# Performance work log

Hardware: AMD Instinct MI355X
Metric: run time of the kernel (lower is better)

## Reference

```python
import jax, jax.numpy as jnp
from jax import lax

D_MODEL = 1024
BATCH = 16
SEQ = 256
DEPTH = 2
DEC_BATCH = 2
DEC_SEQ = 2048

GRID_W = 64
N_EVEN = (DEPTH + 1) // 2
N_ODD = DEPTH // 2
N_DIR = 2
CONV_W = D_MODEL
CONV_TAPS = 3
WKV_W = D_MODEL
WKV_HEAD_DIM = 64
WKV_HEADS = WKV_W // WKV_HEAD_DIM
DECAY_RANK = 64
ICLR_RANK = 64
GN_EPS = 64e-5
GLA_HEADS = 4
GLA_DK_TOTAL = D_MODEL // 2
GLA_DV_TOTAL = D_MODEL
GLA_DK = GLA_DK_TOTAL // GLA_HEADS
GLA_DV = GLA_DV_TOTAL // GLA_HEADS
GLA_GATE_RANK = 16
GLA_GATE_NORM = 16.0
GLA_CHUNK = 64
EVEN_IN = 4 * CONV_W + 4 * WKV_W
ODD_IN = 2 * GLA_DK_TOTAL + 2 * GLA_DV_TOTAL
EVEN_SPLITS = [CONV_W, 2 * CONV_W, 3 * CONV_W, 4 * CONV_W, 4 * CONV_W + WKV_W, 4 * CONV_W + 2 * WKV_W, 4 * CONV_W + 3 * WKV_W]
ODD_SPLITS = [GLA_DK_TOTAL, 2 * GLA_DK_TOTAL, 2 * GLA_DK_TOTAL + GLA_DV_TOTAL]
NORM_EPS = 1e-6


def _rmsnorm(x, g):
    xf = x.astype(jnp.float32)
    y = xf * lax.rsqrt(jnp.mean(xf * xf, axis=-1, keepdims=True) + NORM_EPS)
    return (y * g.astype(jnp.float32)).astype(x.dtype)


def _short_conv(u, w, row_len):
    b, t, ch = u.shape
    ug = u.reshape(b, t // row_len, row_len, ch)
    up = jnp.pad(ug, ((0, 0), (0, 0), (1, 1), (0, 0)))
    y = w[0] * up[:, :, :-2] + w[1] * up[:, :, 1:-1] + w[2] * up[:, :, 2:]
    return y.reshape(b, t, ch)


def _orient(xf, xb):
    return jnp.stack([xf, jnp.flip(xb, axis=1)], axis=0)


def _unorient(o):
    return o[0] + jnp.flip(o[1], axis=1)


def _wkv7_scan(r, w, k, kk, a, v, s0):
    def step(s, inp):
        r_t, w_t, k_t, kk_t, a_t, v_t = inp
        s_kk = jnp.einsum('zbhvk,zbhk->zbhv', s, kk_t)
        s = (s * w_t[..., None, :] - s_kk[..., :, None] * (kk_t * a_t)[..., None, :]
             + v_t[..., :, None] * k_t[..., None, :])
        return s, jnp.einsum('zbhvk,zbhk->zbhv', s, r_t)
    xs = tuple(jnp.moveaxis(z, 2, 0) for z in (r, w, k, kk, a, v))
    s_fin, o = lax.scan(step, s0, xs)
    return jnp.moveaxis(o, 0, 2), s_fin


def _gla_chunk_scan(q, k, v, g, s0):
    z, b, t, h, _ = q.shape
    n = t // GLA_CHUNK

    def chunks(x):
        return x.reshape(z, b, n, GLA_CHUNK, h, x.shape[-1]).transpose(2, 0, 1, 4, 3, 5)

    mask = jnp.tril(jnp.ones((GLA_CHUNK, GLA_CHUNK), dtype=bool))

    def step(s, inp):
        q_c, k_c, v_c, g_c = inp
        bc = jnp.cumsum(g_c, axis=-2)
        b_last = bc[..., -1:, :]
        qe = q_c * jnp.exp(bc)
        ke = k_c * jnp.exp(-bc)
        att = jnp.where(mask, jnp.einsum('zbhid,zbhjd->zbhij', qe, ke), 0.0)
        o = jnp.einsum('zbhij,zbhje->zbhie', att, v_c) + jnp.einsum('zbhid,zbhde->zbhie', qe, s)
        s = (jnp.exp(b_last)[..., 0, :, None] * s
             + jnp.einsum('zbhjd,zbhje->zbhde', k_c * jnp.exp(b_last - bc), v_c))
        return s, o

    s_fin, o = lax.scan(step, s0, (chunks(q), chunks(k), chunks(v), chunks(g)))
    o = o.transpose(1, 2, 0, 4, 3, 5).reshape(z, b, t, h, v.shape[-1])
    return o, s_fin


def _mixer_conv_wkv(h, s0, row_len, w_in, w_out, conv_w, w0, w1, w2, a0, a1, a2,
                    k_k, k_a, r_k, ln_w, ln_b):
    f32 = jnp.float32
    b, t, _ = h.shape
    heads = lambda z: z.reshape(z.shape[:-1] + (WKV_HEADS, WKV_HEAD_DIM))
    u, gb, gc, zc, r, k, v, zw = jnp.split(h @ w_in, EVEN_SPLITS, axis=-1)
    o_conv = jax.nn.silu(zc) * gb * _short_conv(gc * u, conv_w, row_len)
    hf = h.astype(f32)
    w_raw = w0[:, None, None, :] + jnp.einsum('zbtr,zrc->zbtc', jnp.tanh(jnp.einsum('btd,zdr->zbtr', hf, w1)), w2)
    decay = jnp.exp(-jnp.exp(-jax.nn.softplus(-w_raw) - 0.5))
    iclr = jax.nn.sigmoid(a0[:, None, None, :] + jnp.einsum('zbtr,zrc->zbtc', jnp.einsum('btd,zdr->zbtr', hf, a1), a2))
    rf, kf, vf = r.astype(f32), k.astype(f32), v.astype(f32)
    kk = heads(kf * k_k)
    kk = kk / jnp.maximum(jnp.sqrt(jnp.sum(kk * kk, axis=-1, keepdims=True)), 1e-12)
    k_mod = heads(kf[None] * (1.0 + (iclr - 1.0) * k_a))
    decay_h, iclr_h = heads(decay), heads(iclr)
    rh, vh = heads(rf), heads(vf)
    o, s_fin = _wkv7_scan(_orient(rh, rh), _orient(decay_h[0], decay_h[1]), _orient(k_mod[0], k_mod[1]),
                          _orient(kk, kk), _orient(iclr_h[0], iclr_h[1]), _orient(vh, vh), s0.astype(f32))
    o = _unorient(o)
    mu = jnp.mean(o, axis=-1, keepdims=True)
    var = jnp.mean(jnp.square(o - mu), axis=-1, keepdims=True)
    gn = ((o - mu) * lax.rsqrt(var + GN_EPS)).reshape(b, t, WKV_W) * ln_w + ln_b
    bonus = jnp.sum(rh[None] * k_mod * r_k, axis=(0, -1))[..., None] * vh
    o_wkv = (gn + bonus.reshape(b, t, WKV_W)) * jax.nn.silu(zw.astype(f32))
    y = jnp.concatenate([o_conv, o_wkv.astype(h.dtype)], axis=-1) @ w_out
    return y, s_fin


def _mixer_gla(h, s0, w_in, w_out, gk1, gk2, gk_b, g_norm):
    f32 = jnp.float32
    b, t, _ = h.shape
    kh = lambda z: z.reshape(z.shape[:-1] + (GLA_HEADS, GLA_DK))
    vhd = lambda z: z.reshape(z.shape[:-1] + (GLA_HEADS, GLA_DV))
    q, k, v, zg = jnp.split(h @ w_in, ODD_SPLITS, axis=-1)
    hf = h.astype(f32)
    g = jax.nn.log_sigmoid(jnp.einsum('zbtr,zrc->zbtc', jnp.einsum('btd,zdr->zbtr', hf, gk1), gk2)
                           + gk_b[:, None, None, :]) / GLA_GATE_NORM
    g = kh(g)
    qh = kh(q.astype(f32) * GLA_DK ** -0.5)
    khh = kh(k.astype(f32))
    vh = vhd(v.astype(f32))
    o, s_fin = _gla_chunk_scan(_orient(qh, qh), _orient(khh, khh), _orient(vh, vh),
                               _orient(g[0], g[1]), s0.astype(f32))
    o = _unorient(o)
    o = o * lax.rsqrt(jnp.mean(o * o, axis=-1, keepdims=True) + NORM_EPS) * g_norm
    o = o.reshape(b, t, GLA_DV_TOTAL) * jax.nn.silu(zg.astype(f32))
    return o.astype(h.dtype) @ w_out, s_fin


def _trunk(x, cvec, s_wkv, s_gla, row_len, norm_g, ada_w, ada_b, final_g, even, odd):
    f32 = jnp.float32
    new_wkv, new_gla = [], []
    cf = jax.nn.silu(cvec.astype(f32))
    for l in range(DEPTH):
        mod = cf @ ada_w[l].astype(f32) + ada_b[l].astype(f32)
        shift, scale, gate = jnp.split(mod[:, None, :], 3, axis=-1)
        h = (_rmsnorm(x, norm_g[l]).astype(f32) * (1.0 + scale) + shift).astype(x.dtype)
        i = l // 2
        if l % 2 == 0:
            y, s = _mixer_conv_wkv(h, jnp.swapaxes(s_wkv[:, i], 0, 1), row_len, *[p[i] for p in even])
            new_wkv.append(jnp.swapaxes(s, 0, 1))
        else:
            y, s = _mixer_gla(h, jnp.swapaxes(s_gla[:, i], 0, 1), *[p[i] for p in odd])
            new_gla.append(jnp.swapaxes(s, 0, 1))
        x = (x.astype(f32) + gate * y.astype(f32)).astype(x.dtype)
    return _rmsnorm(x, final_g), jnp.stack(new_wkv, axis=1), jnp.stack(new_gla, axis=1)


def setup_inputs(seed: int = 0) -> dict:
    key = jax.random.key(seed)
    ks = iter(jax.random.split(key, 40))
    f32 = jnp.float32
    nrm = lambda shape, s: jax.random.normal(next(ks), shape, f32) * s
    D = D_MODEL
    return {
        'x_prompt': nrm((BATCH, SEQ, D), 1.0),
        'x_sample': nrm((DEC_BATCH, DEC_SEQ, D), 1.0),
        'state_wkv': nrm((DEC_BATCH, N_EVEN, N_DIR, WKV_HEADS, WKV_HEAD_DIM, WKV_HEAD_DIM), 0.3),
        'state_gla': nrm((DEC_BATCH, N_ODD, N_DIR, GLA_HEADS, GLA_DK, GLA_DV), 0.3),
        'c': nrm((DEC_BATCH, D), 1.0),
        'c_ctx': nrm((D,), 1.0),
        'norm_g': 1.0 + nrm((DEPTH, D), 0.02),
        'ada_w': nrm((DEPTH, D, 3 * D), 0.5 * D ** -0.5),
        'ada_b': nrm((DEPTH, 3 * D), 0.01),
        'final_g': 1.0 + nrm((D,), 0.02),
        'e_w_in': nrm((N_EVEN, D, EVEN_IN), D ** -0.5),
        'e_w_out': nrm((N_EVEN, CONV_W + WKV_W, D), (CONV_W + WKV_W) ** -0.5),
        'conv_w': nrm((N_EVEN, CONV_TAPS, CONV_W), 0.5),
        'wkv_w0': jax.random.uniform(next(ks), (N_EVEN, N_DIR, WKV_W), f32, -6.0, 1.0),
        'wkv_w1': nrm((N_EVEN, N_DIR, D, DECAY_RANK), D ** -0.5),
        'wkv_w2': nrm((N_EVEN, N_DIR, DECAY_RANK, WKV_W), 0.1 * DECAY_RANK ** -0.5),
        'wkv_a0': nrm((N_EVEN, N_DIR, WKV_W), 0.5),
        'wkv_a1': nrm((N_EVEN, N_DIR, D, ICLR_RANK), D ** -0.5),
        'wkv_a2': nrm((N_EVEN, N_DIR, ICLR_RANK, WKV_W), 0.1 * ICLR_RANK ** -0.5),
        'wkv_k_k': 0.85 + nrm((N_EVEN, WKV_W), 0.1),
        'wkv_k_a': 1.0 + nrm((N_EVEN, WKV_W), 0.1),
        'wkv_r_k': nrm((N_EVEN, WKV_HEADS, WKV_HEAD_DIM), 0.1),
        'wkv_ln_w': 1.0 + nrm((N_EVEN, WKV_W), 0.02),
        'wkv_ln_b': nrm((N_EVEN, WKV_W), 0.01),
        'o_w_in': nrm((N_ODD, D, ODD_IN), D ** -0.5),
        'o_w_out': nrm((N_ODD, GLA_DV_TOTAL, D), GLA_DV_TOTAL ** -0.5),
        'gla_gk1': nrm((N_ODD, N_DIR, D, GLA_GATE_RANK), D ** -0.5),
        'gla_gk2': nrm((N_ODD, N_DIR, GLA_GATE_RANK, GLA_DK_TOTAL), GLA_GATE_RANK ** -0.5),
        'gla_gk_b': nrm((N_ODD, N_DIR, GLA_DK_TOTAL), 0.5),
        'gla_g_norm': 1.0 + nrm((N_ODD, GLA_DV), 0.02),
    }


def reference(x_prompt, x_sample, state_wkv, state_gla, c, c_ctx, norm_g, ada_w, ada_b, final_g,
              e_w_in, e_w_out, conv_w, wkv_w0, wkv_w1, wkv_w2, wkv_a0, wkv_a1, wkv_a2,
              wkv_k_k, wkv_k_a, wkv_r_k, wkv_ln_w, wkv_ln_b,
              o_w_in, o_w_out, gla_gk1, gla_gk2, gla_gk_b, gla_g_norm):
    even = (e_w_in, e_w_out, conv_w, wkv_w0, wkv_w1, wkv_w2, wkv_a0, wkv_a1, wkv_a2,
            wkv_k_k, wkv_k_a, wkv_r_k, wkv_ln_w, wkv_ln_b)
    odd = (o_w_in, o_w_out, gla_gk1, gla_gk2, gla_gk_b, gla_g_norm)
    n_ctx_req, ctx_len = x_prompt.shape[0], x_prompt.shape[1]
    zero_wkv = jnp.zeros((n_ctx_req,) + state_wkv.shape[1:], jnp.float32)
    zero_gla = jnp.zeros((n_ctx_req,) + state_gla.shape[1:], jnp.float32)
    y_prompt, new_state_wkv, new_state_gla = _trunk(x_prompt, c_ctx[None, :], zero_wkv, zero_gla, ctx_len,
                                                    norm_g, ada_w, ada_b, final_g, even, odd)
    y_sample, _, _ = _trunk(x_sample, c, state_wkv, state_gla, GRID_W,
                            norm_g, ada_w, ada_b, final_g, even, odd)
    return (y_prompt, y_sample, new_state_wkv, new_state_gla)
```

## Files before the change

### kernel.hip

```cpp
#include <hip/hip_runtime.h>
#include <hip/hip_cooperative_groups.h>
#include <cstdio>
namespace cg = cooperative_groups;

#define LAS __attribute__((address_space(3)))
typedef unsigned short bf16_t;
typedef short bf16x8 __attribute__((ext_vector_type(8)));
typedef float f32x4 __attribute__((ext_vector_type(4)));
typedef unsigned u32x4 __attribute__((ext_vector_type(4)));
typedef unsigned u32x2 __attribute__((ext_vector_type(2)));

#ifndef MULTI_LAUNCH
#define MULTI_LAUNCH 0
#endif

constexpr int D = 1024, NTOK = 8192, NPTOK = 4096;
constexpr int N0 = 8448;
constexpr int N1 = 3328;
constexpr int NTHR = 512;
constexpr int LDS_MAIN = 139264;
constexpr int LDS_BYTES = LDS_MAIN + 256;

constexpr size_t MB = 1024 * 1024;
constexpr size_t WS_CTL = 0x1A0000 + 14336;
// ... 232 lines not shown
            if (jc.n0 + nn < jc.N) { u32x4 o; o.x = pk2(tile[(k8 + 0) * 129 + nn], tile[(k8 + 1) * 129 + nn]); o.y = pk2(tile[(k8 + 2) * 129 + nn], tile[(k8 + 3) * 129 + nn]);
                o.z = pk2(tile[(k8 + 4) * 129 + nn], tile[(k8 + 5) * 129 + nn]); o.w = pk2(tile[(k8 + 6) * 129 + nn], tile[(k8 + 7) * 129 + nn]);
                *(u32x4*)(jc.dst + (size_t)(jc.drow0 + jc.n0 + nn) * jc.lddst + jc.k0 + k8) = o; } }
        __syncthreads();
        jc = jn;
#pragma unroll
        for (int i = 0; i < 4; ++i) cur[i] = nxt[i];
    }
}

__device__ void phase_prologue(const Params& p, float* lds) {
    const int tid = threadIdx.x;
    unsigned char* ws = p.ws;
    bf16_t* BT1 = (bf16_t*)(ws + WS_BT1);
    float* MOD = (float*)(ws + WS_MOD);
    constexpr int NGEMV = 192;
    for (int it = blockIdx.x; it < NGEMV; it += gridDim.x) {
        const int l = it / 96, j0 = (it % 96) * 32;
        float* sc = lds;
        float* red = lds + 3072;
        for (int i = tid; i < 3072; i += NTHR) { const int cnd = i >> 10, k = i & 1023; const float v = cnd == 0 ? p.in[5][k] : p.in[4][(cnd - 1) * 1024 + k]; sc[i] = silu(v); }
        __syncthreads();
        const int col = tid & 31, ksp = tid >> 5;
        float a0 = 0.f, a1 = 0.f, a2 = 0.f;
        const float* w = p.in[7] + (size_t)l * 1024 * 3072 + j0 + col;
#pragma unroll 16
        for (int k = ksp * 64; k < ksp * 64 + 64; ++k) { const float wv = w[(size_t)k * 3072]; a0 += sc[k] * wv; a1 += sc[1024 + k] * wv; a2 += sc[2048 + k] * wv; }
        red[(ksp * 3 + 0) * 32 + col] = a0; red[(ksp * 3 + 1) * 32 + col] = a1; red[(ksp * 3 + 2) * 32 + col] = a2;
        __syncthreads();
        if (tid < 96) { const int cnd = tid >> 5, cc = tid & 31; float s = 0.f; for (int q = 0; q < 16; ++q) s += red[(q * 3 + cnd) * 32 + cc];
            MOD[(l * 3 + cnd) * 3072 + j0 + cc] = s + p.in[8][l * 3072 + j0 + cc]; }
        __syncthreads();
    }
    transpose_jobs(p, lds, 0, 1088, 64);
}
__device__ void phase_late_weights(const Params& p, float* lds) {
    const int tid = threadIdx.x;
    bf16_t* BT1 = (bf16_t*)(p.ws + WS_BT1);
    transpose_jobs(p, lds, 1088, 1888, 0);
    { u32x4* z = (u32x4*)(BT1 + (size_t)3104 * 1024); const int n = 224 * 1024 * 2 / 16;
      for (int i = blockIdx.x * NTHR + tid; i < n; i += gridDim.x * NTHR) z[i] = (u32x4){0u, 0u, 0u, 0u}; }
}

__device__ void phase_h(const Params& p, int layer, float* ldsf) {
    const int tid = threadIdx.x, wave = __builtin_amdgcn_readfirstlane(tid >> 6), lane = tid & 63, fr = lane & 15, fq = lane >> 4;
    unsigned char* ws = p.ws;
    const float* MOD = (const float*)(ws + WS_MOD);
    bf16_t* H = (bf16_t*)(ws + WS_H);
    float* X1 = (float*)(ws + WS_X1);
    const bf16_t* Y = (const bf16_t*)(ws + WS_P);
    bf16_t* HL = (bf16_t*)ldsf;
    for (int tb = blockIdx.x * 32; tb < NTOK; tb += gridDim.x * 32) {
#pragma unroll 1
        for (int q = 0; q < 4; ++q) { const int tl = wave * 4 + q, tok = tb + tl;
            const float* xr = tok < NPTOK ? p.in[0] + (size_t)tok * D : p.in[1] + (size_t)(tok - NPTOK) * D;
            const int cond = tok < NPTOK ? 0 : 1 + ((tok - NPTOK) >> 11);
            f32x4 xv[4]; float ss = 0.f;
#pragma unroll
            for (int i = 0; i < 4; ++i) { const int idx = i * 256 + lane * 4; xv[i] = *(const f32x4*)(xr + idx);
                if (layer == 1) { const u32x2 pa = *(const u32x2*)(Y + (size_t)tok * D + idx), pb = *(const u32x2*)(Y + (size_t)NTOK * D + (size_t)tok * D + idx);
                    const f32x4 ya = (f32x4){bflo(pa.x), bfhi(pa.x), bflo(pa.y), bfhi(pa.y)}, yb = (f32x4){bflo(pb.x), bfhi(pb.x), bflo(pb.y), bfhi(pb.y)};
                    const f32x4 gt = *(const f32x4*)(MOD + (0 * 3 + cond) * 3072 + 2048 + idx);
                    xv[i] = xv[i] + gt * (ya + yb); *(f32x4*)(X1 + (size_t)tok * D + idx) = xv[i]; }
                ss += xv[i][0] * xv[i][0] + xv[i][1] * xv[i][1] + xv[i][2] * xv[i][2] + xv[i][3] * xv[i][3]; }
            ss = wave_sum(ss);
            const float rstd = rsqrtf(ss * (1.f / 1024.f) + 1e-6f);
#pragma unroll
            for (int i = 0; i < 4; ++i) { const int idx = i * 256 + lane * 4;
                const f32x4 g = *(const f32x4*)(p.in[6] + layer * D + idx);
                const f32x4 sh = *(const f32x4*)(MOD + (layer * 3 + cond) * 3072 + idx), sc = *(const f32x4*)(MOD + (layer * 3 + cond) * 3072 + 1024 + idx);
                f32x4 h;
#pragma unroll
                for (int j = 0; j < 4; ++j) h[j] = xv[i][j] * rstd * g[j] * (1.f + sc[j]) + sh[j];
                u32x2 w2; w2.x = pk2(h[0], h[1]); w2.y = pk2(h[2], h[3]);
                *(u32x2*)(H + (size_t)tok * D + idx) = w2;
                if (layer == 0) *(u32x2*)(HL + tl * 1032 + idx) = w2; } }
        if (layer == 0) {
            __syncthreads();
            const bf16_t* BL = (const bf16_t*)(ws + WS_BT0) + (size_t)8192 * 1024;
            bf16_t* P = (bf16_t*)(ws + WS_P);
            f32x4 acc[2][2];
#pragma unroll
            for (int mt = 0; mt < 2; ++mt)
#pragma unroll
                for (int n2 = 0; n2 < 2; ++n2) acc[mt][n2] = (f32x4){0.f, 0.f, 0.f, 0.f};
#pragma unroll 16
            for (int ks = 0; ks < 32; ++ks) {
                bf16x8 af[2], bfr[2];
#pragma unroll
                for (int mt = 0; mt < 2; ++mt) af[mt] = *(const bf16x8*)(HL + (mt * 16 + fr) * 1032 + ks * 32 + fq * 8);
#pragma unroll
                for (int n2 = 0; n2 < 2; ++n2) bfr[n2] = *(const bf16x8*)(BL + (size_t)((wave * 2 + n2) * 16 + fr) * 1024 + ks * 32 + fq * 8);
#pragma unroll
                for (int mt = 0; mt < 2; ++mt)
#pragma unroll
                    for (int n2 = 0; n2 < 2; ++n2) acc[mt][n2] = __builtin_amdgcn_mfma_f32_16x16x32_bf16(bfr[n2], af[mt], acc[mt][n2], 0, 0, 0);
            }
#pragma unroll
            for (int mt = 0; mt < 2; ++mt)
#pragma unroll
                for (int n2 = 0; n2 < 2; ++n2)
                    { u32x2 o2; o2.x = pk2(acc[mt][n2][0], acc[mt][n2][1]); o2.y = pk2(acc[mt][n2][2], acc[mt][n2][3]);
                      *(u32x2*)(P + (size_t)(tb + mt * 16 + fr) * N0 + 8192 + (wave * 2 + n2) * 16 + fq * 4) = o2; }
            __syncthreads();
        }
    }
}

__device__ __forceinline__ f32x4 mma_nt(const bf16_t* A, int lda, const bf16_t* B, int ldb, int K, f32x4 acc, int fr, int fq) {
    for (int k0 = 0; k0 < K; k0 += 32) {
        const bf16x8 a = *(const bf16x8*)(A + fr * lda + k0 + fq * 8);
        const bf16x8 b = *(const bf16x8*)(B + fr * ldb + k0 + fq * 8);
        acc = __builtin_amdgcn_mfma_f32_16x16x32_bf16(a, b, acc, 0, 0, 0);
    }
    return acc;
}
__device__ __forceinline__ bf16x8 pack8(float a0, float a1, float a2, float a3, float a4, float a5, float a6, float a7) {
    u32x4 w; w.x = pack2(a0, a1); w.y = pack2(a2, a3); w.z = pack2(a4, a5); w.w = pack2(a6, a7);
    return __builtin_bit_cast(bf16x8, w);
}
__device__ __forceinline__ float dpp_add(float v, float o) { return v + o; }
__device__ __forceinline__ float wave_sum_fast(float v) {
    v += __int_as_float(__builtin_amdgcn_update_dpp(0, __float_as_int(v), 0xB1, 0xF, 0xF, true));
    v += __int_as_float(__builtin_amdgcn_update_dpp(0, __float_as_int(v), 0x4E, 0xF, 0xF, true));
    v += __int_as_float(__builtin_amdgcn_update_dpp(0, __float_as_int(v), 0x141, 0xF, 0xF, true));
    v += __int_as_float(__builtin_amdgcn_update_dpp(0, __float_as_int(v), 0x140, 0xF, 0xF, true));
    v += __shfl_xor(v, 16, 64); v += __shfl_xor(v, 32, 64);
    return v;
}
__device__ __forceinline__ float wave_sum_dpp(float v) {
    v += __int_as_float(__builtin_amdgcn_update_dpp(0, __float_as_int(v), 0xB1, 0xF, 0xF, true));
    v += __int_as_float(__builtin_amdgcn_update_dpp(0, __float_as_int(v), 0x4E, 0xF, 0xF, true));
    v += __int_as_float(__builtin_amdgcn_update_dpp(0, __float_as_int(v), 0x141, 0xF, 0xF, true));
    v += __int_as_float(__builtin_amdgcn_update_dpp(0, __float_as_int(v), 0x140, 0xF, 0xF, true));
    v += __int_as_float(__builtin_amdgcn_update_dpp(0, __float_as_int(v), 0x142, 0xA, 0xF, false));
    v += __int_as_float(__builtin_amdgcn_update_dpp(0, __float_as_int(v), 0x143, 0xC, 0xF, false));
    return __int_as_float(__builtin_amdgcn_readlane(__float_as_int(v), 63));
}
__device__ __forceinline__ float wave_sum_lane63(float v) {
    v += __int_as_float(__builtin_amdgcn_update_dpp(0, __float_as_int(v), 0xB1, 0xF, 0xF, true));
    v += __int_as_float(__builtin_amdgcn_update_dpp(0, __float_as_int(v), 0x4E, 0xF, 0xF, true));
    v += __int_as_float(__builtin_amdgcn_update_dpp(0, __float_as_int(v), 0x141, 0xF, 0xF, true));
    v += __int_as_float(__builtin_amdgcn_update_dpp(0, __float_as_int(v), 0x140, 0xF, 0xF, true));
    v += __int_as_float(__builtin_amdgcn_update_dpp(0, __float_as_int(v), 0x142, 0xA, 0xF, false));
    v += __int_as_float(__builtin_amdgcn_update_dpp(0, __float_as_int(v), 0x143, 0xC, 0xF, false));
    return v;
}
__device__ __forceinline__ float fast_tanh(float x) { const float e = fexp(2.f * x); return 1.f - 2.f * __builtin_amdgcn_rcpf(1.f + e); }
__device__ __forceinline__ bf16x8 pack8h(float a0, float a1, float a2, float a3, float a4, float a5, float a6, float a7) {
    u32x4 w; w.x = pk2(a0, a1); w.y = pk2(a2, a3); w.z = pk2(a4, a5); w.w = pk2(a6, a7);
    return __builtin_bit_cast(bf16x8, w);
}

__device__ void wkv_unit(const Params& p, int u, float* ldsf) {
    const int tid0 = threadIdx.x, lane0 = tid0 & 63, w = __builtin_amdgcn_readfirstlane(tid0 >> 6), fr0 = lane0 & 15, fq0 = lane0 >> 4;
    unsigned char* ws = p.ws;
    unsigned char* lds = (unsigned char*)ldsf;
    const bf16_t* P = (const bf16_t*)(ws + WS_P);
    bf16_t* OD = (bf16_t*)(ws + WS_X1);
    float* BON = (float*)(ws + WS_BON);
    int z, b, hd, sgm, seqT, tok0; bool sample; const int T = 256;
    if (u < 512) { sample = true; z = u >> 8; b = (u >> 7) & 1; hd = (u >> 3) & 15; sgm = u & 7; seqT = 2048; tok0 = NPTOK + b * 2048; }
    else { const int q = u - 512; sample = false; z = q >> 8; b = (q >> 4) & 15; hd = q & 15; sgm = 0; seqT = 256; tok0 = b * 256; }
    const int qbase = sgm * 256;
    bf16_t* RHO = (bf16_t*)(ws + WS_H);
    float* GH = (float*)(ws + WS_BT0);
    bf16_t* TLW = (bf16_t*)(lds + 0);
    bf16_t* TLA = (bf16_t*)(lds + 9216);
    float* HT = (float*)(lds + 18432);
    float* BONL = (float*)(lds + 57344);
    bf16_t* KTr = (bf16_t*)(lds + 20480);
    bf16_t* BTr = (bf16_t*)(lds + 29696);
    bf16_t* KKH = (bf16_t*)(lds + 38912);
    bf16_t* RH = (bf16_t*)(lds + 48128);
    const bf16_t* VS = (const bf16_t*)(lds + 113664 + 2 * 8192);
    bf16_t* TA = (bf16_t*)(lds + 65536);
    bf16_t* NA = (bf16_t*)(lds + 70656);
    float* PC = (float*)(lds + 75776);
    bf16_t* KBm = (bf16_t*)(lds + 76800);
    float* MM = (float*)(lds + 97280);
    float* WA = (float*)(lds + 76800);
    bf16x8 bw[2];
    { const float* W2 = (w >> 2) ? p.in[18] : p.in[15];
#pragma unroll
      for (int ks = 0; ks < 2; ++ks) { float t8[8];
#pragma unroll
        for (int e = 0; e < 8; ++e) t8[e] = W2[(size_t)(z * 64 + ks * 32 + fq0 * 8 + e) * 1024 + hd * 64 + (w & 3) * 16 + fr0];
        bw[ks] = pack8h(t8[0], t8[1], t8[2], t8[3], t8[4], t8[5], t8[6], t8[7]); } }
    f32x4 Sacc[4];
#pragma unroll
    for (int kt = 0; kt < 4; ++kt) Sacc[kt] = (f32x4){0.f, 0.f, 0.f, 0.f};
    if (w >= 4) {
#pragma unroll
        for (int kt = 0; kt < 4; ++kt)
#pragma unroll
            for (int jj = 0; jj < 4; ++jj) Sacc[kt][jj] = (kt * 16 + fq0 * 4 + jj == (w - 4) * 16 + fr0) ? 1.f : 0.f; }
    const int ch = hd * 64 + lane0;
    const float w0c = p.in[13][z * 1024 + ch], a0c = p.in[16][z * 1024 + ch], kkc = p.in[19][ch], kac = p.in[20][ch], rkc = p.in[21][ch];
    bf16_t* RKV = (bf16_t*)(lds + 113664);
    u32x4 tlraw[2], rkvraw[3];
#define WKV_LOAD_RAW(tb_) do { \
        _Pragma("unroll") for (int h_ = 0; h_ < 2; ++h_) { const int idx_ = tid + h_ * NTHR; const int tau_ = idx_ >> 4, sg_ = idx_ & 15; const int t_ = z ? (seqT - 1 - (qbase + (tb_) + tau_)) : (qbase + (tb_) + tau_); \
            tlraw[h_] = *(const u32x4*)(P + (size_t)(tok0 + t_) * N0 + 8192 + (sg_ < 8 ? z * 64 + sg_ * 8 : 128 + z * 64 + (sg_ - 8) * 8)); } \
        { const int tau_ = tid >> 3, sg_ = tid & 7; const int t_ = z ? (seqT - 1 - (qbase + (tb_) + tau_)) : (qbase + (tb_) + tau_); const bf16_t* rp_ = P + (size_t)(tok0 + t_) * N0 + 4096 + hd * 64 + sg_ * 8; \
          rkvraw[0] = *(const u32x4*)rp_; rkvraw[1] = *(const u32x4*)(rp_ + 1024); rkvraw[2] = *(const u32x4*)(rp_ + 2048); } } while (0)
    { const int tid = tid0; WKV_LOAD_RAW(0); }
    __syncthreads();
#pragma unroll 1
    for (int tb = 0; tb < T; tb += 64) {
        int tid = tid0; asm volatile("" : "+v"(tid));
        const int lane = tid & 63, fr = lane & 15, fq = lane >> 4, c = lane;
        const int pcol = ((c >> 5) * 32) + (((c >> 2) & 3) * 8) + (((c >> 4) & 1) * 4) + (c & 3);
#pragma unroll
        for (int h = 0; h < 2; ++h) { const int idx = tid + h * NTHR; const int tau = idx >> 4, sg = idx & 15;
            u32x4 o = tlraw[h];
            if (sg < 8) { o.x = pk2(fast_tanh(bflo(o.x)), fast_tanh(bfhi(o.x))); o.y = pk2(fast_tanh(bflo(o.y)), fast_tanh(bfhi(o.y)));
                          o.z = pk2(fast_tanh(bflo(o.z)), fast_tanh(bfhi(o.z))); o.w = pk2(fast_tanh(bflo(o.w)), fast_tanh(bfhi(o.w))); }
            *(u32x4*)((sg < 8 ? TLW : TLA) + tau * 72 + (sg & 7) * 8) = o; }
#pragma unroll
        for (int h = 0; h < 3; ++h) *(u32x4*)(RKV + h * 4096 + (tid >> 3) * 64 + (tid & 7) * 8) = rkvraw[h];
        lds_barrier();
        if (tb + 64 < T) WKV_LOAD_RAW(tb + 64);
        { const bf16_t* TL = (w >> 2) ? TLA : TLW; float* WAo = WA + (w >> 2) * 64 * 68;
#pragma unroll
          for (int mt = 0; mt < 4; ++mt) { f32x4 acc = (f32x4){0.f, 0.f, 0.f, 0.f};
#pragma unroll
            for (int ks = 0; ks < 2; ++ks) { const bf16x8 a = *(const bf16x8*)(TL + (mt * 16 + fr) * 72 + ks * 32 + fq * 8);
                acc = __builtin_amdgcn_mfma_f32_16x16x32_bf16(a, bw[ks], acc, 0, 0, 0); }
#pragma unroll
            for (int jj = 0; jj < 4; ++jj) WAo[(mt * 16 + fq * 4 + jj) * 68 + (w & 3) * 16 + fr] = acc[jj]; } }
        lds_barrier();
        float kkv[8], kmv[8], bv[8], lwv[8], cum[8], rr[8], bonv[8];
        { float run = 0.f;
#pragma unroll
          for (int i = 0; i < 8; ++i) { const int tau = w * 8 + i; const int t = z ? (seqT - 1 - (qbase + tb + tau)) : (qbase + tb + tau); const int tokg = tok0 + t;
            const float wr_ = w0c + WA[tau * 68 + c], ap = a0c + WA[64 * 68 + tau * 68 + c];
            const float nx = -wr_; const float sp = fmaxf(nx, 0.f) + flog(1.f + fexp(-fabsf(nx)));
            const float lw = -fexp(-sp - 0.5f);
            const float iclr = __builtin_amdgcn_rcpf(1.f + fexp(-ap));
            const float kxi = bf2f(RKV[4096 + tau * 64 + c]); rr[i] = bf2f(RKV[tau * 64 + c]);
            const float kkraw = kxi * kkc;
            const float ssq = wave_sum_fast(kkraw * kkraw);
            const float kk = kkraw * __builtin_amdgcn_rsqf(fmaxf(ssq, 1e-24f));
            const float kmod = kxi * (1.f + (iclr - 1.f) * kac);
            bonv[i] = wave_sum_lane63(rr[i] * kmod * rkc);
            run += lw;
            kkv[i] = kk; kmv[i] = kmod; bv[i] = kk * iclr; lwv[i] = lw; cum[i] = run; }
          HT[w * 64 + c] = run;
          if (lane == 63) {
#pragma unroll
            for (int i = 0; i < 8; ++i) BONL[w * 8 + i] = bonv[i]; } }
        lds_barrier();
        if (tid < 64) { const int t = z ? (seqT - 1 - (qbase + tb + tid)) : (qbase + tb + tid); BON[((size_t)z * NTOK + tok0 + t) * 16 + hd] = BONL[tid]; }
        { const float off = (w & 1) ? HT[(w - 1) * 64 + c] : 0.f; const int cn = w >> 1;
          unsigned kbq[8];
#pragma unroll
          for (int i = 0; i < 8; ++i) { const int tau = w * 8 + i; const int j = (w & 1) * 8 + i;
            const float cm = cum[i] + off;
            const float Pj = fexp(cm), ipj = fexp(-cm), pm1 = fexp(cm - lwv[i]);
            const unsigned kb2 = pk2(-bv[i] * ipj, kmv[i] * ipj);
            KTr[tau * 72 + pcol] = (bf16_t)(kb2 >> 16); BTr[tau * 72 + pcol] = f2bf_hw(bv[i] * ipj);
            const unsigned kr2 = pk2(kkv[i] * pm1, rr[i] * Pj);
            KKH[tau * 72 + pcol] = (bf16_t)(kr2 & 0xFFFFu); RH[tau * 72 + pcol] = (bf16_t)(kr2 >> 16);
            kbq[i] = kb2;
            if (j == 15) PC[cn * 64 + c] = Pj; }
#pragma unroll
          for (int g = 0; g < 2; ++g) { u32x4 o;
              o.x = (kbq[g * 4 + 0] & 0xFFFFu) | (kbq[g * 4 + 1] << 16); o.y = (kbq[g * 4 + 2] & 0xFFFFu) | (kbq[g * 4 + 3] << 16);
              o.z = (kbq[g * 4 + 0] >> 16) | (kbq[g * 4 + 1] & 0xFFFF0000u); o.w = (kbq[g * 4 + 2] >> 16) | (kbq[g * 4 + 3] & 0xFFFF0000u);
              *(u32x4*)(KBm + (cn * 64 + c) * 40 + ((w & 1) * 2 + g) * 8) = o; } }
        lds_barrier();
#pragma unroll
        for (int q2 = 0; q2 < 2; ++q2) { const int id = w * 2 + q2; const int cn = id >> 2, which = id & 3;
          const bf16_t* Am = ((which & 1) ? KTr : BTr) + cn * 16 * 72; const bf16_t* Bm = ((which & 2) ? RH : KKH) + cn * 16 * 72;
          const f32x4 acc = mma_nt(Am, 72, Bm, 72, 64, (f32x4){0.f, 0.f, 0.f, 0.f}, fr, fq);
          f32x4 o;
#pragma unroll
          for (int jj = 0; jj < 4; ++jj) { const int i = fq * 4 + jj, j = fr; const bool keep = (which & 2) ? (i <= j) : (i < j); o[jj] = keep ? acc[jj] : 0.f; }
          *(f32x4*)(MM + (cn * 4 + which) * 256 + fr * 16 + fq * 4) = o; }
        lds_barrier();
        if (w < 4) { const int cn = w, col = lane >> 2, rg = lane & 3;
            const float* MbT = MM + (cn * 4 + 0) * 256 + rg * 4; const float* MkT = MM + (cn * 4 + 1) * 256 + rg * 4;
            float Tc[4], A1[4];
#pragma unroll
            for (int e = 0; e < 4; ++e) { Tc[e] = (rg * 4 + e == col) ? 1.f : 0.f; A1[e] = 0.f; }
#define INV_STEP(l, CTRL) do { const f32x4 mb = *(const f32x4*)(MbT + (l) * 16), mk = *(const f32x4*)(MkT + (l) * 16); \
                const float tl_ = __int_as_float(__builtin_amdgcn_update_dpp(0, __float_as_int(Tc[(l) & 3]), CTRL, 0xF, 0xF, true)); \
                Tc[0] -= mb[0] * tl_; Tc[1] -= mb[1] * tl_; Tc[2] -= mb[2] * tl_; Tc[3] -= mb[3] * tl_; \
                A1[0] += mk[0] * tl_; A1[1] += mk[1] * tl_; A1[2] += mk[2] * tl_; A1[3] += mk[3] * tl_; } while (0)
            INV_STEP(15, 0xFF); INV_STEP(14, 0xFF); INV_STEP(13, 0xFF); INV_STEP(12, 0xFF);
            INV_STEP(11, 0xAA); INV_STEP(10, 0xAA); INV_STEP(9, 0xAA); INV_STEP(8, 0xAA);
            INV_STEP(7, 0x55); INV_STEP(6, 0x55); INV_STEP(5, 0x55); INV_STEP(4, 0x55);
            INV_STEP(3, 0x00); INV_STEP(2, 0x00); INV_STEP(1, 0x00);
#undef INV_STEP
            u32x4 o; o.x = pk2(Tc[0], Tc[1]); o.y = pk2(Tc[2], Tc[3]); o.z = pk2(A1[0], A1[1]); o.w = pk2(A1[2], A1[3]);
            *(u32x4*)(TA + (cn * 16 + col) * 40 + rg * 8) = o; }
        else { const int cn = w - 4, j = lane & 15, ig = lane >> 4;
            const f32x4 nb = *(const f32x4*)(MM + (cn * 4 + 2) * 256 + j * 16 + ig * 4), nk = *(const f32x4*)(MM + (cn * 4 + 3) * 256 + j * 16 + ig * 4);
            u32x4 o; o.x = pk2(-nb[0], -nb[1]); o.y = pk2(-nb[2], -nb[3]); o.z = pk2(nk[0], nk[1]); o.w = pk2(nk[2], nk[3]);
            *(u32x4*)(NA + (cn * 16 + j) * 40 + ig * 8) = o; }
        lds_barrier();
        if (w < 4 || sample) {
            const int vb = w & 3;
            const int t0s = z ? (seqT - 1 - (qbase + tb)) : (qbase + tb);
            const long tstep = z ? -1024 : 1024;
            bf16_t* obase = (w < 4) ? OD + ((size_t)z * NTOK + tok0 + t0s) * 1024 + hd * 64 + vb * 16 + fq * 4 : RHO + ((size_t)z * 4096 + (tok0 - NPTOK) + t0s) * 1024 + hd * 64 + vb * 16 + fq * 4;
#pragma unroll 1
            for (int cn = 0; cn < 4; ++cn) {
                bf16x8 sb[2];
#pragma unroll
                for (int ks = 0; ks < 2; ++ks) sb[ks] = pack8h(Sacc[2 * ks][0], Sacc[2 * ks][1], Sacc[2 * ks][2], Sacc[2 * ks][3], Sacc[2 * ks + 1][0], Sacc[2 * ks + 1][1], Sacc[2 * ks + 1][2], Sacc[2 * ks + 1][3]);
                f32x4 U0 = (f32x4){0.f, 0.f, 0.f, 0.f}, O = (f32x4){0.f, 0.f, 0.f, 0.f};
#pragma unroll
                for (int ks = 0; ks < 2; ++ks) { const bf16x8 a = *(const bf16x8*)(KKH + (cn * 16 + fr) * 72 + ks * 32 + fq * 8);
                    U0 = __builtin_amdgcn_mfma_f32_16x16x32_bf16(a, sb[ks], U0, 0, 0, 0);
                    const bf16x8 ar = *(const bf16x8*)(RH + (cn * 16 + fr) * 72 + ks * 32 + fq * 8);
                    O = __builtin_amdgcn_mfma_f32_16x16x32_bf16(sb[ks], ar, O, 0, 0, 0); }
                float vf[4];
#pragma unroll
                for (int e = 0; e < 4; ++e) vf[e] = (w < 4) ? bf2f(VS[(cn * 16 + fq * 4 + e) * 64 + vb * 16 + fr]) : 0.f;
                const bf16x8 bU0 = pack8h(U0[0], U0[1], U0[2], U0[3], vf[0], vf[1], vf[2], vf[3]);
                const bf16x8 ta = *(const bf16x8*)(TA + (cn * 16 + fr) * 40 + fq * 8);
                const f32x4 U = __builtin_amdgcn_mfma_f32_16x16x32_bf16(ta, bU0, (f32x4){0.f, 0.f, 0.f, 0.f}, 0, 0, 0);
                const bf16x8 bUV = pack8h(U[0], U[1], U[2], U[3], vf[0], vf[1], vf[2], vf[3]);
                const bf16x8 na = *(const bf16x8*)(NA + (cn * 16 + fr) * 40 + fq * 8);
                O = __builtin_amdgcn_mfma_f32_16x16x32_bf16(bUV, na, O, 0, 0, 0);
#pragma unroll
                for (int jj = 0; jj < 1; ++jj) { u32x2 o2; o2.x = pk2(O[0], O[1]); o2.y = pk2(O[2], O[3]); *(u32x2*)(obase + (long)(cn * 16 + fr) * tstep) = o2; }
#pragma unroll
                for (int kt = 0; kt < 4; ++kt) { const bf16x8 kb = *(const bf16x8*)(KBm + (cn * 64 + kt * 16 + fr) * 40 + fq * 8);
                    Sacc[kt] = __builtin_amdgcn_mfma_f32_16x16x32_bf16(kb, bUV, Sacc[kt], 0, 0, 0);
                    const f32x4 pc = *(const f32x4*)(PC + cn * 64 + kt * 16 + fq * 4);
                    Sacc[kt] = Sacc[kt] * pc; }
            }
        }
        lds_barrier();
    }
#undef WKV_LOAD_RAW
    if (!sample) { if (w < 4) { float* so = p.out + (size_t)2 * NPTOK * D + ((size_t)((b * 2 + z) * 16 + hd)) * 4096 + (size_t)(w * 16 + fr0) * 64;
#pragma unroll
        for (int kt = 0; kt < 4; ++kt)
#pragma unroll
            for (int jj = 0; jj < 4; ++jj) so[kt * 16 + fq0 * 4 + jj] = Sacc[kt][jj]; } }
    else { float* so = GH + ((size_t)u * 2 + (w >> 2)) * 4096 + (size_t)((w & 3) * 16 + fr0) * 64;
#pragma unroll
        for (int kt = 0; kt < 4; ++kt)
#pragma unroll
            for (int jj = 0; jj < 4; ++jj) so[kt * 16 + fq0 * 4 + jj] = Sacc[kt][jj]; }
    __syncthreads();
}

__device__ void wkv_fix_unit(const Params& p, int u, float* ldsf) {
    const int tid = threadIdx.x, lane = tid & 63, w = __builtin_amdgcn_readfirstlane(tid >> 6), fr = lane & 15, fq = lane >> 4;
    unsigned char* ws = p.ws;
    bf16_t* OD = (bf16_t*)(ws + WS_X1);
    const bf16_t* RHO = (const bf16_t*)(ws + WS_H);
    const float* GH = (const float*)(ws + WS_BT0);
    const int z = u >> 7, b = (u >> 6) & 1, hd = (u >> 2) & 15, vq = u & 3;
    float* SS = ldsf;
    float* GL = ldsf + 1024;
    bf16_t* SB = (bf16_t*)(ldsf + 1024 + 4096);
    const int v = tid >> 5, kp = (tid & 31) * 2;
    { const float* s0 = p.in[2] + ((size_t)((b * 2 + z) * 16 + hd)) * 4096 + (size_t)(vq * 16 + v) * 64 + kp; SS[v * 64 + kp] = s0[0]; SS[v * 64 + kp + 1] = s0[1]; }
    __syncthreads();
#pragma unroll 1
    for (int sg = 0; sg < 8; ++sg) {
        const int su = ((z * 2 + b) * 16 + hd) * 8 + sg;
        SB[v * 72 + kp] = f2bf_hw(SS[v * 64 + kp]); SB[v * 72 + kp + 1] = f2bf_hw(SS[v * 64 + kp + 1]);
        if (sg < 7) { const f32x4* gsrc = (const f32x4*)(GH + ((size_t)su * 2 + 1) * 4096);
#pragma unroll
            for (int q = 0; q < 2; ++q) ((f32x4*)GL)[tid + q * NTHR] = gsrc[tid + q * NTHR]; }
        __syncthreads();
        const int tlo = z ? (2048 - (sg + 1) * 256) : sg * 256;
#pragma unroll
        for (int q = 0; q < 2; ++q) { const int mt = 2 * w + q;
            f32x4 acc = (f32x4){0.f, 0.f, 0.f, 0.f};
#pragma unroll
            for (int ks = 0; ks < 2; ++ks) { const bf16x8 a = *(const bf16x8*)(RHO + ((size_t)z * 4096 + b * 2048 + tlo + mt * 16 + fr) * 1024 + hd * 64 + ks * 32 + fq * 8);
                const bf16x8 bb = *(const bf16x8*)(SB + fr * 72 + ks * 32 + fq * 8);
                acc = __builtin_amdgcn_mfma_f32_16x16x32_bf16(bb, a, acc, 0, 0, 0); }
            { u32x2* op = (u32x2*)(OD + ((size_t)z * NTOK + NPTOK + b * 2048 + tlo + mt * 16 + fr) * 1024 + hd * 64 + vq * 16 + fq * 4);
              const u32x2 old = *op; u32x2 nw; nw.x = pk2(bflo(old.x) + acc[0], bfhi(old.x) + acc[1]); nw.y = pk2(bflo(old.y) + acc[2], bfhi(old.y) + acc[3]); *op = nw; } }
        if (sg < 7) {
            const float* hsrc = GH + ((size_t)su * 2 + 0) * 4096 + (size_t)(vq * 16 + v) * 64 + kp;
            float a0 = hsrc[0], a1 = hsrc[1];
#pragma unroll 8
            for (int k2 = 0; k2 < 64; ++k2) { const float sv = SS[v * 64 + k2]; a0 += sv * GL[k2 * 64 + kp]; a1 += sv * GL[k2 * 64 + kp + 1]; }
            __syncthreads();
            SS[v * 64 + kp] = a0; SS[v * 64 + kp + 1] = a1;
        }
        __syncthreads();
    }
}
__device__ void phase_wkv_fix(const Params& p, float* lds) {
    for (int it = blockIdx.x; it < 256; it += gridDim.x) wkv_fix_unit(p, it, lds);
}

__device__ void conv_tile(const Params& p, int tile) {
    const int tid = threadIdx.x;
    unsigned char* ws = p.ws;
    const bf16_t* P = (const bf16_t*)(ws + WS_P);
    bf16_t* OC = (bf16_t*)(ws + WS_OC);
    const int cgp = tid & 127, c0 = cgp * 8, sub = tid >> 7;
    float cw0[8], cw1[8], cw2[8];
#pragma unroll
    for (int j = 0; j < 8; ++j) { cw0[j] = p.in[12][c0 + j]; cw1[j] = p.in[12][1024 + c0 + j]; cw2[j] = p.in[12][2048 + c0 + j]; }
    for (int jj = 0; jj < 4; ++jj) {
        const int t = tile * 16 + sub + 4 * jj;
        const int rl = t < NPTOK ? 256 : 64; const int pos = t & (rl - 1);
        const bf16_t* row = P + (size_t)t * N0;
        const u32x4 z4 = (u32x4){0u, 0u, 0u, 0u};
        const u32x4 u1 = *(const u32x4*)(row + c0), g1 = *(const u32x4*)(row + 2048 + c0);
        const u32x4 u0 = pos > 0 ? *(const u32x4*)(row - N0 + c0) : z4, g0 = pos > 0 ? *(const u32x4*)(row - N0 + 2048 + c0) : z4;
        const u32x4 u2 = pos < rl - 1 ? *(const u32x4*)(row + N0 + c0) : z4, g2 = pos < rl - 1 ? *(const u32x4*)(row + N0 + 2048 + c0) : z4;
        const u32x4 gb = *(const u32x4*)(row + 1024 + c0), zc = *(const u32x4*)(row + 3072 + c0);
        u32x4 o;
#pragma unroll
        for (int q = 0; q < 4; ++q) {
            const float y0 = cw0[2 * q] * (bflo(g0[q]) * bflo(u0[q])) + cw1[2 * q] * (bflo(g1[q]) * bflo(u1[q])) + cw2[2 * q] * (bflo(g2[q]) * bflo(u2[q]));
            const float y1 = cw0[2 * q + 1] * (bfhi(g0[q]) * bfhi(u0[q])) + cw1[2 * q + 1] * (bfhi(g1[q]) * bfhi(u1[q])) + cw2[2 * q + 1] * (bfhi(g2[q]) * bfhi(u2[q]));
            o[q] = pack2(silu(bflo(zc[q])) * bflo(gb[q]) * y0, silu(bfhi(zc[q])) * bfhi(gb[q]) * y1);
        }
        *(u32x4*)(OC + (size_t)t * 2048 + c0) = o;
    }
}

__device__ void phase_mix0(const Params& p, float* lds, int rep) {
    (void)rep;
    constexpr int NSCAN = 1024, NCONV = 512;
    for (int it = blockIdx.x; it < NSCAN + NCONV; it += gridDim.x) {
        if (it < NSCAN) wkv_unit(p, it, lds); else conv_tile(p, it - NSCAN);
    }
}

__device__ __forceinline__ float quad_sum(float v) {
    v += __int_as_float(__builtin_amdgcn_update_dpp(0, __float_as_int(v), 0xB1, 0xF, 0xF, true));
    v += __int_as_float(__builtin_amdgcn_update_dpp(0, __float_as_int(v), 0x4E, 0xF, 0xF, true));
    return v;
}
__device__ void phase_wkv_post(const Params& p) {
    const int tid = threadIdx.x, wave = tid >> 6, lane = tid & 63;
    unsigned char* ws = p.ws;
    const bf16_t* P = (const bf16_t*)(ws + WS_P);
    const bf16_t* OD = (const bf16_t*)(ws + WS_X1);
    const float* BON = (const float*)(ws + WS_BON);
    bf16_t* OC = (bf16_t*)(ws + WS_OC);
    const int hh = lane >> 2, ch0 = hh * 64 + (lane & 3) * 16;
    for (int tok = blockIdx.x * 8 + wave; tok < NTOK; tok += gridDim.x * 8) {
        const bf16_t* row = P + (size_t)tok * N0;
        u32x4 a0[2], a1[2], vv[2], zz[2];
#pragma unroll
        for (int h = 0; h < 2; ++h) { a0[h] = *(const u32x4*)(OD + (size_t)tok * 1024 + ch0 + h * 8); a1[h] = *(const u32x4*)(OD + ((size_t)NTOK + tok) * 1024 + ch0 + h * 8);
            vv[h] = *(const u32x4*)(row + 6144 + ch0 + h * 8); zz[h] = *(const u32x4*)(row + 7168 + ch0 + h * 8); }
        const float bon = BON[(size_t)tok * 16 + hh] + BON[((size_t)NTOK + tok) * 16 + hh];
        float o[16]; float s1 = 0.f;
#pragma unroll
        for (int h = 0; h < 2; ++h)
#pragma unroll
            for (int q = 0; q < 4; ++q) { o[h * 8 + 2 * q] = bflo(a0[h][q]) + bflo(a1[h][q]); o[h * 8 + 2 * q + 1] = bfhi(a0[h][q]) + bfhi(a1[h][q]); s1 += o[h * 8 + 2 * q] + o[h * 8 + 2 * q + 1]; }
        const float mu = quad_sum(s1) * (1.f / 64.f);
        float s2 = 0.f;
#pragma unroll
        for (int i = 0; i < 16; ++i) { o[i] -= mu; s2 += o[i] * o[i]; }
        const float rs = rsqrtf(quad_sum(s2) * (1.f / 64.f) + 64e-5f);
        float res[16];
#pragma unroll
        for (int g4 = 0; g4 < 4; ++g4) { const f32x4 lw4 = *(const f32x4*)(p.in[22] + ch0 + g4 * 4), lb4 = *(const f32x4*)(p.in[23] + ch0 + g4 * 4);
#pragma unroll
            for (int e = 0; e < 4; ++e) { const int i = g4 * 4 + e; const unsigned vw = vv[i >> 3][(i & 7) >> 1], zw_ = zz[i >> 3][(i & 7) >> 1];
                const float v1 = (i & 1) ? bfhi(vw) : bflo(vw), z1 = (i & 1) ? bfhi(zw_) : bflo(zw_);
                res[i] = (o[i] * rs * lw4[e] + lb4[e] + bon * v1) * silu(z1); } }
#pragma unroll
        for (int h = 0; h < 2; ++h) { u32x4 w4; w4.x = pk2(res[h * 8 + 0], res[h * 8 + 1]); w4.y = pk2(res[h * 8 + 2], res[h * 8 + 3]); w4.z = pk2(res[h * 8 + 4], res[h * 8 + 5]); w4.w = pk2(res[h * 8 + 6], res[h * 8 + 7]);
            *(u32x4*)(OC + (size_t)tok * 2048 + 1024 + ch0 + h * 8) = w4; }
    }
}

constexpr size_t WS_QE = WS_H;
constexpr size_t WS_KDT = WS_BT0;
constexpr size_t WS_VT = WS_OC + (size_t)NTOK * 1024 * 2;
constexpr size_t WS_EBL = WS_BON + (size_t)2 * NTOK * 16 * 4;
constexpr size_t WS_ATT = WS_P + 52 * MB;

__device__ void gla_a_item(const Params& p, int item, float* ldsf) {
    const int tid = threadIdx.x, lane = tid & 63, w = __builtin_amdgcn_readfirstlane(tid >> 6), fr = lane & 15, fq = lane >> 4;
    unsigned char* ws = p.ws;
    const bf16_t* P1 = (const bf16_t*)(ws + WS_P);
    float* OD = (float*)(ws + WS_P2);
    bf16_t* QEg = (bf16_t*)(ws + WS_QE); bf16_t* KDTg = (bf16_t*)(ws + WS_KDT); bf16_t* VTg = (bf16_t*)(ws + WS_VT); float* EBLg = (float*)(ws + WS_EBL);
    const int hd = item & 3, c = (item >> 2) & 127, z = item >> 9, tok0 = c * 64;
    bf16_t* QE = (bf16_t*)ldsf;
    bf16_t* KE = QE + 64 * 136;
    bf16_t* VT = KE + 64 * 136;
    bf16_t* ATT = VT + 256 * 72;
    float* G = (float*)(ATT + 64 * 72);
    float* L1G = G + 64 * 132;
    float* GK2 = L1G + 1024;
    for (int i = tid; i < 1024; i += NTHR) { const int t = i >> 4, r = i & 15; L1G[i] = bf2f(P1[(size_t)(tok0 + t) * N1 + 3072 + z * 16 + r]); }
    for (int i = tid; i < 2048; i += NTHR) { const int r = i >> 7, d = i & 127; GK2[i] = p.in[27][(size_t)(z * 16 + r) * 512 + hd * 128 + d]; }
#pragma unroll
    for (int ps = 0; ps < 4; ++ps) { const int t = lane, e8 = (ps * 8 + w) * 8;
        const u32x4 v8 = *(const u32x4*)(P1 + (size_t)(tok0 + t) * N1 + 1024 + hd * 256 + e8);
        VT[(e8 + 0) * 72 + t] = (bf16_t)(v8.x & 0xFFFF); VT[(e8 + 1) * 72 + t] = (bf16_t)(v8.x >> 16); VT[(e8 + 2) * 72 + t] = (bf16_t)(v8.y & 0xFFFF); VT[(e8 + 3) * 72 + t] = (bf16_t)(v8.y >> 16);
        VT[(e8 + 4) * 72 + t] = (bf16_t)(v8.z & 0xFFFF); VT[(e8 + 5) * 72 + t] = (bf16_t)(v8.z >> 16); VT[(e8 + 6) * 72 + t] = (bf16_t)(v8.w & 0xFFFF); VT[(e8 + 7) * 72 + t] = (bf16_t)(v8.w >> 16); }
    const int d = tid & 127, tq = tid >> 7;
    const float gbias = p.in[28][z * 512 + hd * 128 + d];
    bf16_t qraw[16], kraw[16];
#pragma unroll
    for (int i = 0; i < 16; ++i) { const size_t row = (size_t)(tok0 + tq * 16 + i) * N1; qraw[i] = P1[row + hd * 128 + d]; kraw[i] = P1[row + 512 + hd * 128 + d]; }
    __syncthreads();
    { float run = 0.f;
#pragma unroll 4
      for (int i = 0; i < 16; ++i) { const int t = z ? (tq * 16 + 15 - i) : (tq * 16 + i);
        float x = gbias;
#pragma unroll
        for (int r = 0; r < 16; ++r) x += L1G[t * 16 + r] * GK2[r * 128 + d];
        const float ls = fminf(x, 0.f) - flog(1.f + fexp(-fabsf(x)));
        run += ls * (1.f / 16.f);
        G[t * 132 + d] = run; } }
    __syncthreads();
    { const int lastr = z ? 0 : 15;
      const float t0 = G[(0 + lastr) * 132 + d], t1 = G[(16 + lastr) * 132 + d], t2 = G[(32 + lastr) * 132 + d], t3 = G[(48 + lastr) * 132 + d];
      const float blast = t0 + t1 + t2 + t3;
      float off;
      if (z == 0) off = tq == 0 ? 0.f : (tq == 1 ? t0 : (tq == 2 ? t0 + t1 : t0 + t1 + t2));
      else off = tq == 3 ? 0.f : (tq == 2 ? t3 : (tq == 1 ? t3 + t2 : t3 + t2 + t1));
      if (tq == 0) EBLg[(size_t)(z * 128 + c) * 512 + hd * 128 + d] = fexp(blast);
      unsigned kdp[8];
#pragma unroll
      for (int i = 0; i < 16; ++i) { const int t = tq * 16 + i;
        const float bc = G[t * 132 + d] + off;
        const float q = bf2f(qraw[i]) * 0.08838834764831845f, k = bf2f(kraw[i]);
        const bf16_t qe = f2bf(q * fexp(bc));
        QE[t * 136 + d] = qe; KE[t * 136 + d] = f2bf(k * fexp(-bc));
        const unsigned kd = (unsigned)f2bf(k * fexp(blast - bc));
        if (i & 1) kdp[i >> 1] |= kd << 16; else kdp[i >> 1] = kd; }
      bf16_t* kdst = KDTg + ((size_t)(((z * 128 + c) * 4 + hd) * 128 + d)) * 64 + tq * 16;
      *(u32x4*)kdst = (u32x4){kdp[0], kdp[1], kdp[2], kdp[3]}; *(u32x4*)(kdst + 8) = (u32x4){kdp[4], kdp[5], kdp[6], kdp[7]}; }
    __syncthreads();
#pragma unroll
    for (int q2 = 0; q2 < 2; ++q2) { const int idx = q2 * NTHR + tid; const int t = idx >> 4, d8 = (idx & 15) * 8;
        *(u32x4*)(QEg + ((size_t)z * NTOK + tok0 + t) * 512 + hd * 128 + d8) = *(const u32x4*)(QE + t * 136 + d8); }
    if (z == 0) {
#pragma unroll
        for (int q4 = 0; q4 < 4; ++q4) { const int idx = q4 * NTHR + tid; const int e = idx >> 3, t8 = (idx & 7) * 8;
            *(u32x4*)(VTg + ((size_t)((c * 4 + hd) * 256 + e)) * 64 + t8) = *(const u32x4*)(VT + e * 72 + t8); } }
#pragma unroll
    for (int q2 = 0; q2 < 2; ++q2) { const int tA = 2 * w + q2, ia = tA >> 2, ja = tA & 3;
        f32x4 a4 = (f32x4){0.f, 0.f, 0.f, 0.f};
        if (z ? (ja >= ia) : (ja <= ia)) a4 = mma_nt(QE + ia * 16 * 136, 136, KE + ja * 16 * 136, 136, 128, a4, fr, fq);
#pragma unroll
        for (int jj = 0; jj < 4; ++jj) { const int i = ia * 16 + fq * 4 + jj, j = ja * 16 + fr; const bool keep = z ? (j >= i) : (j <= i); ATT[i * 72 + j] = f2bf(keep ? a4[jj] : 0.f); } }
    __syncthreads();
    { bf16_t* ATTg = (bf16_t*)(ws + WS_ATT) + ((size_t)((z * 128 + c) * 4 + hd)) * 4096;
      const int i = tid >> 3, j8 = (tid & 7) * 8;
      *(u32x4*)(ATTg + i * 64 + j8) = *(const u32x4*)(ATT + i * 72 + j8); }
    __syncthreads();
}

__device__ void phase_gla_a(const Params& p, float* lds) {
    for (int it = blockIdx.x; it < 1024; it += gridDim.x) gla_a_item(p, it, lds);
}

struct GlaFrags { bf16x8 kdt[2]; u32x4 vts; u32x4 qes[2]; bf16x8 att[2]; f32x4 ebl; };

template <int NE>
__device__ __forceinline__ void gla_b_unit_t(const Params& p, int z, int b, int hd, int e0, int nch, int ch0, bool sample, float* ldsf) {
    const int tid = threadIdx.x, lane = tid & 63, w = __builtin_amdgcn_readfirstlane(tid >> 6), fr = lane & 15, fq = lane >> 4;
    unsigned char* ws = p.ws;
    bf16_t* OD = (bf16_t*)(ws + WS_P2);
    const bf16_t* QEg = (const bf16_t*)(ws + WS_QE); const bf16_t* KDTg = (const bf16_t*)(ws + WS_KDT); const bf16_t* VTg = (const bf16_t*)(ws + WS_VT); const float* EBLg = (const float*)(ws + WS_EBL);
    const bf16_t* ATTg = (const bf16_t*)(ws + WS_ATT);
    constexpr int NQ = NE / 2;
    bf16_t* ST = (bf16_t*)ldsf;
    bf16_t* VTL = ST + 2 * 64 * 136;
    bf16_t* QEL = VTL + 2 * 64 * 72;
    f32x4 Sacc[NE];
    if (sample) { const float* s0 = p.in[3] + ((size_t)((b * 2 + z) * 4 + hd)) * 32768 + e0 + fr;
#pragma unroll
        for (int et = 0; et < NE; ++et)
#pragma unroll
            for (int jj = 0; jj < 4; ++jj) Sacc[et][jj] = s0[(size_t)(w * 16 + fq * 4 + jj) * 256 + et * 16]; }
    else {
#pragma unroll
        for (int et = 0; et < NE; ++et) Sacc[et] = (f32x4){0.f, 0.f, 0.f, 0.f}; }
// ... 246 lines not shown
```

Measured before the change: 732.5 us.

## Fold short-conv work into idle waves of prompt WKV scan units

Removes the separate conv_tile work items from the mixer phase. The gated short convolution is now computed by the otherwise idle upper waves of the prompt-side WKV scan units, two tokens per thread, inside the chunk loop. The aim is to overlap conv memory traffic with the scan and shorten the phase's work list. The risk is longer prompt WKV units, because the conv work now sits on their critical path between barriers.

After: 719.8 us. About the same (-1.7%).

```diff
diff --git a/kernel.hip b/kernel.hip
--- a/kernel.hip
+++ b/kernel.hip
@@ -408,6 +408,35 @@
     return __builtin_bit_cast(bf16x8, w);
 }
 
+__device__ __forceinline__ void conv_pair(const Params& p, int t0, int c0) {
+    unsigned char* ws = p.ws;
+    const bf16_t* P = (const bf16_t*)(ws + WS_P);
+    bf16_t* OC = (bf16_t*)(ws + WS_OC);
+    const int rl = t0 < NPTOK ? 256 : 64; const int pos0 = t0 & (rl - 1);
+    const bool hasp = pos0 > 0, hasn = pos0 + 2 < rl;
+    const bf16_t* row0 = P + (size_t)t0 * N0 + c0;
+    const u32x4 z4 = (u32x4){0u, 0u, 0u, 0u};
+    u32x4 uu[4], gg[4], gb[2], zc[2];
+    uu[0] = hasp ? *(const u32x4*)(row0 - N0) : z4; gg[0] = hasp ? *(const u32x4*)(row0 - N0 + 2048) : z4;
+#pragma unroll
+    for (int j = 0; j < 2; ++j) { uu[j + 1] = *(const u32x4*)(row0 + (size_t)j * N0); gg[j + 1] = *(const u32x4*)(row0 + (size_t)j * N0 + 2048);
+        gb[j] = *(const u32x4*)(row0 + (size_t)j * N0 + 1024); zc[j] = *(const u32x4*)(row0 + (size_t)j * N0 + 3072); }
+    uu[3] = hasn ? *(const u32x4*)(row0 + (size_t)2 * N0) : z4; gg[3] = hasn ? *(const u32x4*)(row0 + (size_t)2 * N0 + 2048) : z4;
+    float cw[3][8];
+#pragma unroll
+    for (int k = 0; k < 3; ++k) { const f32x4 a = *(const f32x4*)(p.in[12] + k * 1024 + c0), b = *(const f32x4*)(p.in[12] + k * 1024 + c0 + 4);
+        cw[k][0] = a[0]; cw[k][1] = a[1]; cw[k][2] = a[2]; cw[k][3] = a[3]; cw[k][4] = b[0]; cw[k][5] = b[1]; cw[k][6] = b[2]; cw[k][7] = b[3]; }
+#pragma unroll
+    for (int j = 0; j < 2; ++j) { u32x4 o;
+#pragma unroll
+        for (int q = 0; q < 4; ++q) {
+            const float y0 = cw[0][2 * q] * (bflo(gg[j][q]) * bflo(uu[j][q])) + cw[1][2 * q] * (bflo(gg[j + 1][q]) * bflo(uu[j + 1][q])) + cw[2][2 * q] * (bflo(gg[j + 2][q]) * bflo(uu[j + 2][q]));
+            const float y1 = cw[0][2 * q + 1] * (bfhi(gg[j][q]) * bfhi(uu[j][q])) + cw[1][2 * q + 1] * (bfhi(gg[j + 1][q]) * bfhi(uu[j + 1][q])) + cw[2][2 * q + 1] * (bfhi(gg[j + 2][q]) * bfhi(uu[j + 2][q]));
+            o[q] = pk2(silu(bflo(zc[j][q])) * bflo(gb[j][q]) * y0, silu(bfhi(zc[j][q])) * bfhi(gb[j][q]) * y1);
+        }
+        *(u32x4*)(OC + (size_t)(t0 + j) * 2048 + c0) = o; }
+}
+
 __device__ void wkv_unit(const Params& p, int u, float* ldsf) {
     const int tid0 = threadIdx.x, lane0 = tid0 & 63, w = __builtin_amdgcn_readfirstlane(tid0 >> 6), fr0 = lane0 & 15, fq0 = lane0 >> 4;
     unsigned char* ws = p.ws;
@@ -589,6 +618,9 @@
                     const f32x4 pc = *(const f32x4*)(PC + cn * 64 + kt * 16 + fq * 4);
                     Sacc[kt] = Sacc[kt] * pc; }
             }
+        } else {
+            const int slot = (u - 512) * 4 + (tb >> 6);
+            conv_pair(p, slot * 4 + ((tid - 256) >> 7) * 2, ((tid - 256) & 127) * 8);
         }
         lds_barrier();
     }
@@ -683,10 +715,8 @@
 
 __device__ void phase_mix0(const Params& p, float* lds, int rep) {
     (void)rep;
-    constexpr int NSCAN = 1024, NCONV = 512;
-    for (int it = blockIdx.x; it < NSCAN + NCONV; it += gridDim.x) {
-        if (it < NSCAN) wkv_unit(p, it, lds); else conv_tile(p, it - NSCAN);
-    }
+    constexpr int NSCAN = 1024;
+    for (int it = blockIdx.x; it < NSCAN; it += gridDim.x) wkv_unit(p, it, lds);
 }
 
 __device__ __forceinline__ float quad_sum(float v) {
```
